# Performance work log

Hardware: AMD Instinct MI355X
Metric: run time of the kernel (lower is better)

Reference implementation:

```python
"""Hybrid decoder layer with parallel head groups (Hymba-style integration).

One layer computes:
  h  = RMSNorm(x)
  z  = h @ W_in, whose columns are split into
       [pool channels | MLA q-latent | MLA kv-latent | MLA rope key | memory-query]
  y  = concat(PoolMixer(z_pool), MLA(z_q, z_kv, z_kr), MemXAttn(z_mq, mem)) @ W_o
  x  = x + y
  x  = x + ConvGLU(RMSNorm(x))

Inputs:  x (BATCH, SEQ, D_MODEL), mem (BATCH, MEM_LEN, D_MODEL), per-layer weights
         stacked with a leading DEPTH axis.
Output:  (BATCH, SEQ, D_MODEL)
"""
import math
import jax, jax.numpy as jnp
from jax import lax

D_MODEL = 2048
BATCH = 4
SEQ = 8192
DEPTH = 1

MEM_LEN = 256
D_MIX = D_MODEL
POOL_WIDTH = D_MIX // 4
POOL_WINDOWS = (2, 4, 8, 16)
POOL_GROUPS = len(POOL_WINDOWS)
POOL_GROUP_DIM = POOL_WIDTH // POOL_GROUPS
MLA_V_DIM = 128
MLA_HEADS = (D_MIX // 2) // MLA_V_DIM
MLA_NOPE_DIM = 128
MLA_ROPE_DIM = 64
MLA_QK_DIM = MLA_NOPE_DIM + MLA_ROPE_DIM
Q_LORA_RANK = 512
KV_LORA_RANK = 256
X_HEADS = 4
X_WIDTH = D_MIX // 4
X_HEAD_DIM = X_WIDTH // X_HEADS
D_FF = 5632
CONV_WIDTH = 3
ROPE_THETA = 10000.0
NORM_EPS = 1e-6
Q_BLOCK = 128

IN_COLS = POOL_WIDTH + Q_LORA_RANK + KV_LORA_RANK + MLA_ROPE_DIM + X_WIDTH
IN_SPLITS = (
    POOL_WIDTH,
    POOL_WIDTH + Q_LORA_RANK,
    POOL_WIDTH + Q_LORA_RANK + KV_LORA_RANK,
    POOL_WIDTH + Q_LORA_RANK + KV_LORA_RANK + MLA_ROPE_DIM,
)


def rms_norm(x, g):
    xf = x.astype(jnp.float32)
    y = xf * lax.rsqrt(jnp.mean(xf * xf, axis=-1, keepdims=True) + NORM_EPS)
    return (y * g.astype(jnp.float32)).astype(x.dtype)


def apply_rope(x, pos):
    half = x.shape[-1] // 2
    inv_freq = 1.0 / (ROPE_THETA ** (jnp.arange(half, dtype=jnp.float32) / half))
    ang = pos.astype(jnp.float32)[:, None] * inv_freq[None, :]
    cos = jnp.cos(ang)[None, :, None, :]
    sin = jnp.sin(ang)[None, :, None, :]
    xf = x.astype(jnp.float32)
    x1, x2 = xf[..., :half], xf[..., half:]
    return jnp.concatenate([x1 * cos - x2 * sin, x2 * cos + x1 * sin], axis=-1).astype(x.dtype)


def pool_mixer(p, w_pool, pool_scale):
    B, S, _ = p.shape
    pf = p.astype(jnp.float32).reshape(B, S, POOL_GROUPS, POOL_GROUP_DIM)
    csum = jnp.cumsum(pf, axis=1)
    t = jnp.arange(S)
    outs = []
    for gi, w in enumerate(POOL_WINDOWS):
        cg = csum[:, :, gi]
        lag = jnp.pad(cg, ((0, 0), (w, 0), (0, 0)))[:, :S]
        cnt = jnp.minimum(t + 1, w).astype(jnp.float32)[None, :, None]
        outs.append((cg - lag) / cnt - pf[:, :, gi])
    d = jnp.stack(outs, axis=2).astype(p.dtype)
    y = jnp.einsum('bsgc,gcd->bsgd', d, w_pool).reshape(B, S, POOL_WIDTH)
    return y * pool_scale


def causal_attention_blocks(q, k, v):
    B, S, H, D = q.shape
    Dv = v.shape[-1]
    nb = S // Q_BLOCK
    scale = 1.0 / math.sqrt(D)
    qb = q.reshape(B, nb, Q_BLOCK, H, D).transpose(1, 0, 2, 3, 4)
    kpos = jnp.arange(S)

    def one_block(args):
        qblk, i = args
        qpos = i * Q_BLOCK + jnp.arange(Q_BLOCK)
        s = jnp.einsum('bqhd,bkhd->bhqk', qblk, k).astype(jnp.float32) * scale
        mask = kpos[None, :] <= qpos[:, None]
        s = jnp.where(mask[None, None], s, -jnp.inf)
        pr = jax.nn.softmax(s, axis=-1).astype(v.dtype)
        return jnp.einsum('bhqk,bkhd->bqhd', pr, v)

    o = lax.map(one_block, (qb, jnp.arange(nb)))
    return o.transpose(1, 0, 2, 3, 4).reshape(B, S, H, Dv)


def mla_mixer(q_lat, kv_lat, k_rope, pos, g_q_lat, w_q_up, g_kv_lat, w_kv_up, g_q_mla, g_k_mla):
    B, S, _ = q_lat.shape
    q = (rms_norm(q_lat, g_q_lat) @ w_q_up).reshape(B, S, MLA_HEADS, MLA_QK_DIM)
    kv = (rms_norm(kv_lat, g_kv_lat) @ w_kv_up).reshape(B, S, MLA_HEADS, MLA_NOPE_DIM + MLA_V_DIM)
    k_nope, v = kv[..., :MLA_NOPE_DIM], kv[..., MLA_NOPE_DIM:]
    k_r = jnp.broadcast_to(k_rope[:, :, None, :], (B, S, MLA_HEADS, MLA_ROPE_DIM))
    k = jnp.concatenate([k_nope, k_r], axis=-1)
    q = rms_norm(q, g_q_mla)
    k = rms_norm(k, g_k_mla)
    q = jnp.concatenate([q[..., :MLA_NOPE_DIM], apply_rope(q[..., MLA_NOPE_DIM:], pos)], axis=-1)
    k = jnp.concatenate([k[..., :MLA_NOPE_DIM], apply_rope(k[..., MLA_NOPE_DIM:], pos)], axis=-1)
    o = causal_attention_blocks(q, k, v)
    return o.reshape(B, S, MLA_HEADS * MLA_V_DIM)


def memory_cross_attention(xq, mem, g_mem, w_mem_kv, g_q_x, g_k_x):
    B, S, _ = xq.shape
    M = mem.shape[1]
    q = rms_norm(xq.reshape(B, S, X_HEADS, X_HEAD_DIM), g_q_x)
    mkv = rms_norm(mem, g_mem) @ w_mem_kv
    k = rms_norm(mkv[..., :X_WIDTH].reshape(B, M, X_HEADS, X_HEAD_DIM), g_k_x)
    v = mkv[..., X_WIDTH:].reshape(B, M, X_HEADS, X_HEAD_DIM)
    s = jnp.einsum('bshd,bmhd->bhsm', q, k).astype(jnp.float32) * (1.0 / math.sqrt(X_HEAD_DIM))
    pr = jax.nn.softmax(s, axis=-1).astype(v.dtype)
    o = jnp.einsum('bhsm,bmhd->bshd', pr, v)
    return o.reshape(B, S, X_WIDTH)


def conv_glu_ffn(h, w_gate, w_up, conv_w, conv_b, w_down):
    S = h.shape[1]
    g = h @ w_gate
    gp = jnp.pad(g, ((0, 0), (CONV_WIDTH - 1, 0), (0, 0)))
    gc = conv_b
    for j in range(CONV_WIDTH):
        gc = gc + conv_w[j] * gp[:, j:j + S]
    return (jax.nn.silu(gc) * (h @ w_up)) @ w_down


def setup_inputs(seed: int = 0) -> dict:
    key = jax.random.key(seed)
    ks = jax.random.split(key, 24)
    f32 = jnp.float32
    L = DEPTH

    def nrm(k, shape, scale):
        return jax.random.normal(k, shape, f32) * scale

    def gain(k, n):
        return 1.0 + 0.02 * jax.random.normal(k, (L, n), f32)

    return {
        "x": nrm(ks[0], (BATCH, SEQ, D_MODEL), 1.0),
        "mem": nrm(ks[1], (BATCH, MEM_LEN, D_MODEL), 1.0),
        "g_mix": gain(ks[2], D_MODEL),
        "w_in": nrm(ks[3], (L, D_MODEL, IN_COLS), D_MODEL ** -0.5),
        "g_q_lat": gain(ks[4], Q_LORA_RANK),
        "w_q_up": nrm(ks[5], (L, Q_LORA_RANK, MLA_HEADS * MLA_QK_DIM), Q_LORA_RANK ** -0.5),
        "g_kv_lat": gain(ks[6], KV_LORA_RANK),
        "w_kv_up": nrm(ks[7], (L, KV_LORA_RANK, MLA_HEADS * (MLA_NOPE_DIM + MLA_V_DIM)), KV_LORA_RANK ** -0.5),
        "g_q_mla": gain(ks[8], MLA_QK_DIM),
        "g_k_mla": gain(ks[9], MLA_QK_DIM),
        "w_pool": nrm(ks[10], (L, POOL_GROUPS, POOL_GROUP_DIM, POOL_GROUP_DIM), POOL_GROUP_DIM ** -0.5),
        "pool_scale": 1.0 + 0.1 * jax.random.normal(ks[11], (L, POOL_WIDTH), f32),
        "g_mem": gain(ks[12], D_MODEL),
        "w_mem_kv": nrm(ks[13], (L, D_MODEL, 2 * X_WIDTH), D_MODEL ** -0.5),
        "g_q_x": gain(ks[14], X_HEAD_DIM),
        "g_k_x": gain(ks[15], X_HEAD_DIM),
        "w_o": nrm(ks[16], (L, D_MIX, D_MODEL), D_MIX ** -0.5),
        "g_ffn": gain(ks[17], D_MODEL),
        "w_gate": nrm(ks[18], (L, D_MODEL, D_FF), D_MODEL ** -0.5),
        "w_up": nrm(ks[19], (L, D_MODEL, D_FF), D_MODEL ** -0.5),
        "conv_w": nrm(ks[20], (L, CONV_WIDTH, D_FF), CONV_WIDTH ** -0.5),
        "conv_b": nrm(ks[21], (L, D_FF), 0.01),
        "w_down": nrm(ks[22], (L, D_FF, D_MODEL), D_FF ** -0.5),
    }


def reference(x, mem, g_mix, w_in, g_q_lat, w_q_up, g_kv_lat, w_kv_up, g_q_mla, g_k_mla,
              w_pool, pool_scale, g_mem, w_mem_kv, g_q_x, g_k_x, w_o, g_ffn,
              w_gate, w_up, conv_w, conv_b, w_down):
    S = x.shape[1]
    pos = jnp.arange(S)
    for l in range(DEPTH):
        h = rms_norm(x, g_mix[l])
        z = h @ w_in[l]
        z_pool, z_q, z_kv, z_kr, z_mq = jnp.split(z, IN_SPLITS, axis=-1)
        y_pool = pool_mixer(z_pool, w_pool[l], pool_scale[l])
        y_mla = mla_mixer(z_q, z_kv, z_kr, pos, g_q_lat[l], w_q_up[l], g_kv_lat[l],
                          w_kv_up[l], g_q_mla[l], g_k_mla[l])
        y_mem = memory_cross_attention(z_mq, mem, g_mem[l], w_mem_kv[l], g_q_x[l], g_k_x[l])
        x = x + jnp.concatenate([y_pool, y_mla, y_mem], axis=-1) @ w_o[l]
        x = x + conv_glu_ffn(rms_norm(x, g_ffn[l]), w_gate[l], w_up[l], conv_w[l], conv_b[l], w_down[l])
    return x
```

## Files before the change

kernel.hip:

```cpp
#include <hip/hip_runtime.h>
#include <hip/hip_cooperative_groups.h>
#include <cstdio>
#include <cstdint>
#include <cmath>
namespace cg = cooperative_groups;

#ifndef MK_SPLIT
#define MK_SPLIT 0
#endif

constexpr int NB = 4, SEQ = 8192, T = NB * SEQ, DM = 2048, MEML = 256, MROWS = NB * MEML;
constexpr int ZC = 2048;
constexpr int C_POOL = 0, C_Q = 512, C_KV = 1024, C_KR = 1280, C_MQ = 1344, IN_COLS = 1856;
constexpr int DFF = 5632;
constexpr float EPS = 1e-6f;
constexpr int NPHASE = 11;

#define LAS __attribute__((address_space(3)))
typedef unsigned short bf16_t;
typedef short bf16x8 __attribute__((ext_vector_type(8)));
typedef short s16x4 __attribute__((ext_vector_type(4)));
typedef float f32x4 __attribute__((ext_vector_type(4)));
typedef float f32x16 __attribute__((ext_vector_type(16)));
typedef unsigned u32x4 __attribute__((ext_vector_type(4)));
typedef unsigned u32x2 __attribute__((ext_vector_type(2)));

constexpr size_t MiB = 1u << 20;
constexpr size_t WS_SS = 1 * MiB;
constexpr size_t WS_SSQQ = 1 * MiB + 256 * 1024, WS_SSQKV = 1 * MiB + 512 * 1024;
constexpr size_t WS_WIN = 2 * MiB, WS_WQ = 10 * MiB, WS_WKV = 12 * MiB, WS_WPOOL = 13 * MiB, WS_WMEM = 14 * MiB, WS_WO = 18 * MiB;
constexpr size_t WS_WG = 26 * MiB, WS_WU = 48 * MiB, WS_WD = 70 * MiB, WS_MEMN = 92 * MiB, WS_MKV = 96 * MiB, WS_MKF = 98 * MiB, WS_ROPE = 99 * MiB;
constexpr size_t WS_XN = 128 * MiB, WS_Z = 256 * MiB, WS_DP = 384 * MiB, WS_QN = 416 * MiB, WS_KVN = 448 * MiB, WS_XQ = 464 * MiB;
constexpr size_t WS_QR = 496 * MiB, WS_KVR = 592 * MiB, WS_KF = 720 * MiB, WS_Y = 816 * MiB;
constexpr size_t WS_QF = 128 * MiB;
constexpr size_t WS_H2 = 128 * MiB, WS_G = 256 * MiB, WS_ACT = 608 * MiB, WS_END = 960 * MiB;

constexpr int LDS_BYTES = 147456;

struct Params {
    const float* in[23];
    float* out;
    unsigned char* ws;
    float inv_freq[32];
    int ph_lo, ph_hi;
};

__device__ __forceinline__ unsigned f2bf(float f) { unsigned u = __builtin_bit_cast(unsigned, f); return (u + 0x7fffu + ((u >> 16) & 1u)) >> 16; }
__device__ __forceinline__ unsigned cvt_pk_bf16(float lo, float hi) { unsigned r; asm volatile("v_cvt_pk_bf16_f32 %0, %1, %2" : "=v"(r) : "v"(lo), "v"(hi)); return r; }
__device__ __forceinline__ unsigned pk2(float lo, float hi) { return cvt_pk_bf16(lo, hi); }
__device__ __forceinline__ float bflo(unsigned w) { return __uint_as_float(w << 16); }
__device__ __forceinline__ float bfhi(unsigned w) { return __uint_as_float(w & 0xffff0000u); }
__device__ __forceinline__ void unpack8(u32x4 w, float* f) {
    f[0] = bflo(w.x); f[1] = bfhi(w.x); f[2] = bflo(w.y); f[3] = bfhi(w.y); f[4] = bflo(w.z); f[5] = bfhi(w.z); f[6] = bflo(w.w); f[7] = bfhi(w.w);
}
__device__ __forceinline__ u32x4 pack8f(const float* f) { u32x4 w; w.x = pk2(f[0], f[1]); w.y = pk2(f[2], f[3]); w.z = pk2(f[4], f[5]); w.w = pk2(f[6], f[7]); return w; }
__device__ __forceinline__ float wave_sum(float v) {
#pragma unroll
    for (int o = 1; o < 64; o <<= 1) v += __shfl_xor(v, o);
    return v;
}
#define LDS_WAIT() asm volatile("s_waitcnt lgkmcnt(0)" ::: "memory")

namespace pg8 {
constexpr int BM = 256, BK = 64, HALF = 128, HTB = HALF * BK * 2, STAGE_BYTES = 8 * HTB, NXCD = 8, WGM = 8;
__device__ __forceinline__ int lds_byte(int r, int c) { const int st = (r >> 4) * 2 + (c >> 5), rr = r & 15, cc = c & 31, ob = rr * 64 + cc * 2; return st * 1024 + (ob ^ (((ob >> 9) & 1) << 5)); }
__device__ __forceinline__ void stage_rc(int b, int& R, int& C) { const int st = b / 1024, sb = b % 1024, swz = sb ^ (((sb >> 9) & 1) << 5); R = (st >> 1) * 16 + swz / 64; C = (st & 1) * 32 + (swz % 64) / 2; }
__device__ __forceinline__ int perm32(int rho) { const int n = rho >> 4, i = rho & 15; return 8 * (i >> 2) + 4 * n + (i & 3); }

struct Unit { int pm, pn; };
struct Gemm { const bf16_t* A; const bf16_t* Bt; int M, N, K, lda; };

struct StaticOrder {
    int nM, nN, nwg, G, c;
    __device__ void init(int M, int N, int G_, int c_) { nM = M / BM; nN = N / BM; nwg = nM * nN; G = G_; c = c_; }
    __device__ bool next(int i, Unit& u) const {
        const long L = (long)i * G + c; if (L >= nwg) return false;
        int wgid = (int)L; { const int q = nwg / NXCD, r = nwg % NXCD, xcd = wgid % NXCD, off = wgid / NXCD; wgid = (xcd < r ? xcd * (q + 1) : r * (q + 1) + (xcd - r) * q) + off; }
        const int nig = WGM * nN, gid = wgid / nig, fm = gid * WGM, gsz = (nM - fm) < WGM ? (nM - fm) : WGM;
        u.pm = fm + ((wgid % nig) % gsz); u.pn = (wgid % nig) / gsz; return true;
    }
};

struct EpiBf16 {
    static constexpr bool PERM = true, POST = false;
    bf16_t* O; int ldc;
    __device__ __forceinline__ void operator()(const f32x4 (&acc)[2][2][4][2], const Unit& u, int wr, int wc, int fr, int fq) const {
        const int row0 = u.pm * BM + wr * 64 + fr, col0 = u.pn * BM + wc * 32 + 8 * fq;
#pragma unroll
        for (int ai = 0; ai < 2; ++ai)
#pragma unroll
            for (int m = 0; m < 4; ++m) { bf16_t* rowp = O + (size_t)(row0 + ai * HALF + m * 16) * ldc + col0;
#pragma unroll
                for (int bj = 0; bj < 2; ++bj) { const f32x4 v0 = acc[ai][bj][m][0], v1 = acc[ai][bj][m][1];
                    u32x4 w; w.x = cvt_pk_bf16(v0[0], v0[1]); w.y = cvt_pk_bf16(v0[2], v0[3]); w.z = cvt_pk_bf16(v1[0], v1[1]); w.w = cvt_pk_bf16(v1[2], v1[3]);
                    *(u32x4*)(rowp + bj * HALF) = w; } }
    }
};
struct EpiResF32 {
    static constexpr bool PERM = false, POST = false;
    const float* base; float* out; int ldc;
    __device__ __forceinline__ void operator()(const f32x4 (&acc)[2][2][4][2], const Unit& u, int wr, int wc, int fr, int fq) const {
        const int row0 = u.pm * BM + wr * 64 + fr, col0 = u.pn * BM + wc * 32 + 4 * fq;
#pragma unroll
        for (int ai = 0; ai < 2; ++ai)
#pragma unroll
            for (int m = 0; m < 4; ++m) { const size_t off = (size_t)(row0 + ai * HALF + m * 16) * ldc + col0;
                f32x4 bs[2][2];
#pragma unroll
                for (int bj = 0; bj < 2; ++bj)
#pragma unroll
                    for (int n = 0; n < 2; ++n) bs[bj][n] = *(const f32x4*)(base + off + bj * HALF + n * 16);
#pragma unroll
                for (int bj = 0; bj < 2; ++bj)
#pragma unroll
                    for (int n = 0; n < 2; ++n) *(f32x4*)(out + off + bj * HALF + n * 16) = bs[bj][n] + acc[ai][bj][m][n];
                if (m & 1) asm volatile("" ::: "memory"); }
    }
};
struct EpiResNorm {
    static constexpr bool PERM = true, POST = false;
    const float* base; float* out; const float* g; bf16_t* H; float* ss; int ldc;
    __device__ __forceinline__ void operator()(const f32x4 (&acc)[2][2][4][2], const Unit& u, int wr, int wc, int fr, int fq) const {
        const int row0 = u.pm * BM + wr * 64 + fr, col0 = u.pn * BM + wc * 32 + 8 * fq;
        f32x4 gv[2][2];
#pragma unroll
        for (int bj = 0; bj < 2; ++bj)
#pragma unroll
            for (int n = 0; n < 2; ++n) gv[bj][n] = *(const f32x4*)(g + col0 + bj * HALF + 4 * n);
#pragma unroll
        for (int ai = 0; ai < 2; ++ai)
#pragma unroll
            for (int m = 0; m < 4; ++m) { const int row = row0 + ai * HALF + m * 16; const size_t off = (size_t)row * ldc + col0;
                f32x4 x[2][2]; float s = 0.f;
#pragma unroll
                for (int bj = 0; bj < 2; ++bj)
#pragma unroll
                    for (int n = 0; n < 2; ++n) x[bj][n] = *(const f32x4*)(base + off + bj * HALF + 4 * n);
#pragma unroll
                for (int bj = 0; bj < 2; ++bj) {
#pragma unroll
                    for (int n = 0; n < 2; ++n) { x[bj][n] = x[bj][n] + acc[ai][bj][m][n]; *(f32x4*)(out + off + bj * HALF + 4 * n) = x[bj][n];
                        s += (x[bj][n][0] * x[bj][n][0] + x[bj][n][1] * x[bj][n][1]) + (x[bj][n][2] * x[bj][n][2] + x[bj][n][3] * x[bj][n][3]); }
                    const f32x4 h0 = x[bj][0] * gv[bj][0], h1 = x[bj][1] * gv[bj][1];
                    u32x4 w; w.x = cvt_pk_bf16(h0[0], h0[1]); w.y = cvt_pk_bf16(h0[2], h0[3]); w.z = cvt_pk_bf16(h1[0], h1[1]); w.w = cvt_pk_bf16(h1[2], h1[3]);
                    *(u32x4*)(H + off + bj * HALF) = w; }
                s += __shfl_xor(s, 16); s += __shfl_xor(s, 32);
                if (fq == 0) atomicAdd(ss + row, s);
                if (m & 1) asm volatile("" ::: "memory"); }
    }
};
struct EpiBf16Rs {
    static constexpr bool PERM = true, POST = false;
    bf16_t* O; int ldc; const float* ss; float inv_n;
    __device__ __forceinline__ void operator()(const f32x4 (&acc)[2][2][4][2], const Unit& u, int wr, int wc, int fr, int fq) const {
        const int row0 = u.pm * BM + wr * 64 + fr, col0 = u.pn * BM + wc * 32 + 8 * fq;
#pragma unroll
        for (int ai = 0; ai < 2; ++ai)
#pragma unroll
            for (int m = 0; m < 4; ++m) { const int row = row0 + ai * HALF + m * 16; bf16_t* rowp = O + (size_t)row * ldc + col0;
                const float rs = __builtin_amdgcn_rsqf(ss[row] * inv_n + EPS);
#pragma unroll
                for (int bj = 0; bj < 2; ++bj) { const f32x4 v0 = acc[ai][bj][m][0] * rs, v1 = acc[ai][bj][m][1] * rs;
                    u32x4 w; w.x = cvt_pk_bf16(v0[0], v0[1]); w.y = cvt_pk_bf16(v0[2], v0[3]); w.z = cvt_pk_bf16(v1[0], v1[1]); w.w = cvt_pk_bf16(v1[2], v1[3]);
                    *(u32x4*)(rowp + bj * HALF) = w; } }
    }
};
struct EpiKv {
    static constexpr bool PERM = true, POST = true;
    unsigned char* wsb; const float* gk;
    static constexpr int ldc = 2048; static constexpr float inv_n = 1.f / 256;
#define O ((bf16_t*)(wsb + WS_KVR))
#define ss ((const float*)(wsb + WS_SSQKV))
#define Z ((const bf16_t*)(wsb + WS_Z))
#define rt ((const float2*)(wsb + WS_ROPE))
#define KF ((bf16_t*)(wsb + WS_KF))
    __device__ __forceinline__ void operator()(const f32x4 (&acc)[2][2][4][2], const Unit& u, int wr, int wc, int fr, int fq) const {
        const int row0 = u.pm * BM + wr * 64 + fr, col0 = u.pn * BM + wc * 32 + 8 * fq;
#pragma unroll
// ... 507 lines not shown
}
__device__ __forceinline__ void xcd_barrier(const XcdBarrier& b) {
    asm volatile("s_waitcnt vmcnt(0)" ::: "memory");
    __syncthreads();
    if (threadIdx.x == 0) {
        unsigned* bar = b.bar;
        __builtin_amdgcn_s_waitcnt(0);
        unsigned nloc = b.st[0], nx = b.st[1];
        if (nloc == 0u) { xcd_barrier_complete(bar, b.x, nloc, nx); b.st[0] = nloc; b.st[1] = nx; }
        const unsigned old = xb_add(&bar[XB_XSUB(b.x)], 1u);
        const unsigned gen = old / nloc;
        if (old + 1u == (gen + 1u) * nloc) {
            __builtin_amdgcn_fence(__ATOMIC_RELEASE, "agent");
            asm volatile("s_waitcnt vmcnt(0)" ::: "memory");
            const unsigned og = xb_add(&bar[XB_TOP], 1u);
            const unsigned tg = og / nx;
            if (og + 1u == (tg + 1u) * nx) xb_add(&bar[XB_TOPGEN], 1u);
            else XB_SPIN(xb_ld(&bar[XB_TOPGEN]) == tg, bar);
            __builtin_amdgcn_fence(__ATOMIC_ACQUIRE, "agent");
            xb_add(&bar[XB_XGEN(b.x)], 1u);
            asm volatile("s_waitcnt vmcnt(0)" ::: "memory");
        } else {
            XB_SPIN(xb_ld(&bar[XB_XGEN(b.x)]) == gen, bar);
            __builtin_amdgcn_fence(__ATOMIC_ACQUIRE, "agent");
            asm volatile("s_waitcnt vmcnt(0)" ::: "memory");
        }
    }
    __syncthreads();
}

struct Frame {
    LAS unsigned char* lds;
    int tid, lane, wave, vcu, G;
};

__device__ __forceinline__ void p0_transpose_item(const float* W, int K, int N, bf16_t* WT, LAS float* scr, int item, int lane, const float* gk = nullptr) {
    const int nblk = N / 32, kb = item / nblk, nb = item % nblk, k0 = 64 * kb, n0 = 32 * nb;
    float tv_[32];
#pragma unroll
    for (int i = 0; i < 32; ++i) tv_[i] = W[(size_t)(k0 + 2 * i + (lane >> 5)) * N + n0 + (lane & 31)];
    if (gk) {
#pragma unroll
        for (int i = 0; i < 32; ++i) tv_[i] *= gk[k0 + 2 * i + (lane >> 5)]; }
#pragma unroll
    for (int i = 0; i < 32; ++i) scr[(2 * i + (lane >> 5)) * 33 + (lane & 31)] = tv_[i];
    LDS_WAIT(); asm volatile("" ::: "memory");
    const int c = lane & 7;
#pragma unroll
    for (int j = 0; j < 4; ++j) { const int n = (lane >> 3) + 8 * j; const LAS float* s = scr + (8 * c) * 33 + n;
        u32x4 o; o.x = pk2(s[0 * 33], s[1 * 33]); o.y = pk2(s[2 * 33], s[3 * 33]); o.z = pk2(s[4 * 33], s[5 * 33]); o.w = pk2(s[6 * 33], s[7 * 33]);
        *(u32x4*)(WT + (size_t)(n0 + n) * K + k0 + 8 * c) = o; }
    LDS_WAIT(); asm volatile("" ::: "memory");
}
__device__ __forceinline__ void rms_row_2048(const float* xrow, const float* g, bf16_t* orow, int lane) {
    const f32x4* xr = (const f32x4*)xrow + lane; const f32x4* gr = (const f32x4*)g + lane;
    f32x4 v[8]; float s = 0.f;
#pragma unroll
    for (int j = 0; j < 8; ++j) { v[j] = xr[64 * j]; s += (v[j].x * v[j].x + v[j].y * v[j].y) + (v[j].z * v[j].z + v[j].w * v[j].w); }
    const float rstd = __builtin_amdgcn_rsqf(wave_sum(s) * (1.f / DM) + EPS);
    u32x2* o8 = (u32x2*)orow + lane;
#pragma unroll
    for (int j = 0; j < 8; ++j) { const f32x4 gg = gr[64 * j]; u32x2 w; w.x = pk2(v[j].x * rstd * gg.x, v[j].y * rstd * gg.y); w.y = pk2(v[j].z * rstd * gg.z, v[j].w * rstd * gg.w); o8[64 * j] = w; }
}

__device__ __forceinline__ void rms_row2_2048(const float* xa, const float* xb, const float* g, bf16_t* oa, bf16_t* ob, int lane) {
    const f32x4* ra = (const f32x4*)xa + lane; const f32x4* rb = (const f32x4*)xb + lane; const f32x4* gr = (const f32x4*)g + lane;
    f32x4 va[8], vb[8]; float sa = 0.f, sb = 0.f;
#pragma unroll
    for (int j = 0; j < 8; ++j) { va[j] = ra[64 * j]; vb[j] = rb[64 * j]; }
#pragma unroll
    for (int j = 0; j < 8; ++j) { sa += (va[j].x * va[j].x + va[j].y * va[j].y) + (va[j].z * va[j].z + va[j].w * va[j].w); sb += (vb[j].x * vb[j].x + vb[j].y * vb[j].y) + (vb[j].z * vb[j].z + vb[j].w * vb[j].w); }
    const float rsa = __builtin_amdgcn_rsqf(wave_sum(sa) * (1.f / DM) + EPS), rsb = __builtin_amdgcn_rsqf(wave_sum(sb) * (1.f / DM) + EPS);
    u32x2* o8a = (u32x2*)oa + lane; u32x2* o8b = (u32x2*)ob + lane;
#pragma unroll
    for (int j = 0; j < 8; ++j) { const f32x4 gg = gr[64 * j]; u32x2 w;
        w.x = pk2(va[j].x * rsa * gg.x, va[j].y * rsa * gg.y); w.y = pk2(va[j].z * rsa * gg.z, va[j].w * rsa * gg.w); o8a[64 * j] = w;
        w.x = pk2(vb[j].x * rsb * gg.x, vb[j].y * rsb * gg.y); w.y = pk2(vb[j].z * rsb * gg.z, vb[j].w * rsb * gg.w); o8b[64 * j] = w; }
}
#define O ((bf16_t*)(wsb + WS_KVR))
#define Z ((const bf16_t*)(wsb + WS_Z))
#define rt ((const float2*)(wsb + WS_ROPE))
#define KF ((bf16_t*)(wsb + WS_KF))
__device__ __forceinline__ void kv_post(unsigned char* wsb, const float* gk, const pg8::Unit& u, int tid_in) {
    int tid = tid_in; asm volatile("" : "+v"(tid));
    const int j = tid & 7, h = u.pn;
    float g[24];
#pragma unroll
    for (int c = 0; c < 3; ++c)
#pragma unroll
        for (int e = 0; e < 8; ++e) g[c * 8 + e] = gk[c * 64 + j * 8 + e];
    u32x4 w[4][3]; f32x4 rr[4][4];
#pragma unroll
    for (int ps = 0; ps < 4; ++ps) { const int row = u.pm * 256 + (tid >> 3) + 64 * ps; const int pos = row & (SEQ - 1);
        const bf16_t* kp = O + (size_t)row * 2048 + h * 256 + j * 8;
        w[ps][0] = *(const u32x4*)kp; w[ps][1] = *(const u32x4*)(kp + 64); w[ps][2] = *(const u32x4*)(Z + (size_t)row * ZC + C_KR + j * 8);
        const f32x4* r4 = (const f32x4*)(rt + (size_t)pos * 32 + (j & 3) * 8);
#pragma unroll
        for (int e = 0; e < 4; ++e) rr[ps][e] = r4[e]; }
#pragma unroll
    for (int ps = 0; ps < 4; ++ps) { const int row = u.pm * 256 + (tid >> 3) + 64 * ps;
        float v[24], cs[8], sn[8];
#pragma unroll
        for (int e = 0; e < 4; ++e) { const f32x4 t = rr[ps][e]; cs[2 * e] = t.x; sn[2 * e] = t.y; cs[2 * e + 1] = t.z; sn[2 * e + 1] = t.w; }
        unpack8(w[ps][0], v); unpack8(w[ps][1], v + 8); unpack8(w[ps][2], v + 16);
        float s2 = 0.f;
#pragma unroll
        for (int e = 0; e < 24; ++e) s2 += v[e] * v[e];
        s2 += __shfl_xor(s2, 1); s2 += __shfl_xor(s2, 2); s2 += __shfl_xor(s2, 4);
        const float rstd = __builtin_amdgcn_rsqf(s2 * (1.f / 192) + EPS);
#pragma unroll
        for (int e = 0; e < 24; ++e) v[e] = v[e] * rstd * g[e];
#pragma unroll
        for (int e = 0; e < 8; ++e) { const float own = v[16 + e], oth = __shfl_xor(own, 4);
            v[16 + e] = (j < 4) ? (own * cs[e] - oth * sn[e]) : (own * cs[e] + oth * sn[e]); }
        bf16_t* op = KF + (size_t)row * 1536 + h * 192 + j * 8;
        *(u32x4*)op = pack8f(v); *(u32x4*)(op + 64) = pack8f(v + 8); *(u32x4*)(op + 128) = pack8f(v + 16); }
}
#undef O
#undef Z
#undef rt
#undef KF
enum { I_X = 0, I_MEM, I_GMIX, I_WIN, I_GQLAT, I_WQUP, I_GKVLAT, I_WKVUP, I_GQMLA, I_GKMLA, I_WPOOL, I_PSCALE, I_GMEM, I_WMEMKV, I_GQX, I_GKX, I_WO, I_GFFN,
       I_WGATE, I_WUP, I_CONVW, I_CONVB, I_WDOWN };

__device__ __forceinline__ void phase0(const Params& p, Frame& F) {
    unsigned char* ws = p.ws;
    LAS float* scr = (LAS float*)(F.lds + F.wave * 16384);
    const int gw = F.vcu * 8 + F.wave, NGW = F.G * 8, lane = F.lane;
    constexpr int N_IN = (DM / 64) * (IN_COLS / 32), N_Q = (512 / 64) * (1536 / 32), N_KV = (256 / 64) * (2048 / 32), N_MEM = (DM / 64) * (1024 / 32),
                  N_O = (DM / 64) * (DM / 32), N_G = (DM / 64) * (DFF / 32), N_D = (DFF / 64) * (DM / 32);
    constexpr int NITEMS = N_IN + N_Q + N_KV + N_MEM + N_O + 2 * N_G + N_D;
    for (int it = gw; it < NITEMS; it += NGW) {
        int r = it;
        if (r < N_IN) { p0_transpose_item(p.in[I_WIN], DM, IN_COLS, (bf16_t*)(ws + WS_WIN), scr, r, lane); continue; } r -= N_IN;
        if (r < N_Q) { p0_transpose_item(p.in[I_WQUP], 512, 1536, (bf16_t*)(ws + WS_WQ), scr, r, lane, p.in[I_GQLAT]); continue; } r -= N_Q;
        if (r < N_KV) { p0_transpose_item(p.in[I_WKVUP], 256, 2048, (bf16_t*)(ws + WS_WKV), scr, r, lane, p.in[I_GKVLAT]); continue; } r -= N_KV;
        if (r < N_MEM) { p0_transpose_item(p.in[I_WMEMKV], DM, 1024, (bf16_t*)(ws + WS_WMEM), scr, r, lane); continue; } r -= N_MEM;
        if (r < N_O) { p0_transpose_item(p.in[I_WO], DM, DM, (bf16_t*)(ws + WS_WO), scr, r, lane); continue; } r -= N_O;
        if (r < N_G) { p0_transpose_item(p.in[I_WGATE], DM, DFF, (bf16_t*)(ws + WS_WG), scr, r, lane); continue; } r -= N_G;
        if (r < N_G) { p0_transpose_item(p.in[I_WUP], DM, DFF, (bf16_t*)(ws + WS_WU), scr, r, lane); continue; } r -= N_G;
        p0_transpose_item(p.in[I_WDOWN], DFF, DM, (bf16_t*)(ws + WS_WD), scr, r, lane);
    }
    { bf16_t* wt = (bf16_t*)(ws + WS_WIN) + (size_t)IN_COLS * DM; const int n16 = (ZC - IN_COLS) * DM * 2 / 16; const u32x4 z = {0u, 0u, 0u, 0u};
      for (int i = gw * 64 + lane; i < n16; i += NGW * 64) ((u32x4*)wt)[i] = z; }
    { bf16_t* wt = (bf16_t*)(ws + WS_WPOOL); const float* wp = p.in[I_WPOOL]; const float* sc = p.in[I_PSCALE];
      for (int i = gw * 64 + lane; i < 512 * 512; i += NGW * 64) { const int n = i >> 9, k = i & 511; float v = 0.f;
          if ((n >> 7) == (k >> 7)) v = wp[(size_t)(n >> 7) * 16384 + (k & 127) * 128 + (n & 127)] * sc[n];
          wt[i] = (bf16_t)f2bf(v); } }
    { float* ss = (float*)(ws + WS_SS); for (int i = gw * 64 + lane; i < T; i += NGW * 64) ss[i] = 0.f; }
    { float2* rt = (float2*)(ws + WS_ROPE);
      for (int i = gw * 64 + lane; i < SEQ * 32; i += NGW * 64) { const int pos = i >> 5, k = i & 31; const float ang = (float)pos * p.inv_freq[k];
          float s, c; sincosf(ang, &s, &c); rt[i] = make_float2(c, s); } }
    for (int m = gw; m < T; m += 2 * NGW) { const int m2 = (m + NGW < T) ? m + NGW : m;
        rms_row2_2048(p.in[I_X] + (size_t)m * DM, p.in[I_X] + (size_t)m2 * DM, p.in[I_GMIX], (bf16_t*)(ws + WS_XN) + (size_t)m * DM, (bf16_t*)(ws + WS_XN) + (size_t)m2 * DM, lane); }
    for (int m = gw; m < MROWS; m += NGW) rms_row_2048(p.in[I_MEM] + (size_t)m * DM, p.in[I_GMEM], (bf16_t*)(ws + WS_MEMN) + (size_t)m * DM, lane);
}

__device__ __forceinline__ void phase2(const Params& p, Frame& F) {
    unsigned char* ws = p.ws; const int lane = F.lane;
    const bool split = F.G >= 64; const int gw = (split ? (int)blockIdx.x - 16 : (int)blockIdx.x) * 8 + F.wave, NGW = (split ? F.G - 16 : F.G) * 8;
    const bf16_t* Z = (const bf16_t*)(ws + WS_Z);
    float gq[8], gkv[8], gx[8];
#pragma unroll
    for (int e = 0; e < 8; ++e) { gq[e] = p.in[I_GQLAT][lane * 8 + e]; gkv[e] = p.in[I_GKVLAT][(lane & 31) * 8 + e]; gx[e] = p.in[I_GQX][(lane & 15) * 8 + e]; }
    for (int m = gw; m < T; m += NGW) {
        const bf16_t* zr = Z + (size_t)m * ZC; const int tt = m & (SEQ - 1);
        const int w = 2 << (lane >> 4); const int cnt = (tt + 1) < w ? (tt + 1) : w;
        u32x4 wr_[16];
#pragma unroll
        for (int j = 0; j < 16; ++j) wr_[j] = *(const u32x4*)(zr - (size_t)(j < cnt ? j : 0) * ZC + lane * 8);
        const u32x4 wq = *(const u32x4*)(zr + C_Q + lane * 8), wkv = *(const u32x4*)(zr + C_KV + (lane & 31) * 8);
        { float s[8], self[8], f[8];
          unpack8(wr_[0], self);
#pragma unroll
          for (int e = 0; e < 8; ++e) s[e] = self[e];
#pragma unroll
          for (int j = 1; j < 16; ++j) { unpack8(wr_[j], f); const float on = j < cnt ? 1.f : 0.f;
#pragma unroll
              for (int e = 0; e < 8; ++e) s[e] = fmaf(on, f[e], s[e]); }
          const float ic = __builtin_amdgcn_rcpf((float)cnt);
#pragma unroll
          for (int e = 0; e < 8; ++e) f[e] = s[e] * ic - self[e];
          *(u32x4*)((bf16_t*)(ws + WS_DP) + (size_t)m * 512 + lane * 8) = pack8f(f); }
        { float v[8]; unpack8(wq, v); float ss = 0.f;
#pragma unroll
          for (int e = 0; e < 8; ++e) ss += v[e] * v[e];
          const float sq = wave_sum(ss); if (lane == 0) ((float*)(ws + WS_SSQQ))[m] = sq; }
        { float v[8]; unpack8(wkv, v); float ss = 0.f;
#pragma unroll
          for (int e = 0; e < 8; ++e) ss += v[e] * v[e];
          if (lane >= 32) ss = 0.f;
          const float sq = wave_sum(ss); if (lane == 0) ((float*)(ws + WS_SSQKV))[m] = sq; }
    }
}

__device__ __forceinline__ void phase4(const Params& p, Frame& F) {
    unsigned char* ws = p.ws; const int gw = F.vcu * 8 + F.wave, NGW = F.G * 8, lane = F.lane;
    {
    float gkx[8];
#pragma unroll
    for (int e = 0; e < 8; ++e) gkx[e] = p.in[I_GKX][(lane & 15) * 8 + e];
    for (int m = gw; m < MROWS; m += NGW) {
        float v[8]; unpack8(*(const u32x4*)((const bf16_t*)(ws + WS_MKV) + (size_t)m * 1024 + lane * 8), v); float ss = 0.f;
#pragma unroll
        for (int e = 0; e < 8; ++e) ss += v[e] * v[e];
        ss += __shfl_xor(ss, 1); ss += __shfl_xor(ss, 2); ss += __shfl_xor(ss, 4); ss += __shfl_xor(ss, 8);
        const float rstd = __builtin_amdgcn_rsqf(ss * (1.f / 128) + EPS);
#pragma unroll
        for (int e = 0; e < 8; ++e) v[e] = v[e] * rstd * gkx[e];
        *(u32x4*)((bf16_t*)(ws + WS_MKF) + (size_t)m * 512 + lane * 8) = pack8f(v);
    }
    }
    const int head = lane >> 3, j = lane & 7;
    float gq[24], gk[24];
#pragma unroll
    for (int c = 0; c < 3; ++c)
#pragma unroll
        for (int e = 0; e < 8; ++e) { gq[c * 8 + e] = p.in[I_GQMLA][c * 64 + j * 8 + e]; gk[c * 8 + e] = p.in[I_GKMLA][c * 64 + j * 8 + e]; }
    const float2* rt = (const float2*)(ws + WS_ROPE);
    const bf16_t* Z = (const bf16_t*)(ws + WS_Z);
    for (int m0 = gw; m0 < T; m0 += 2 * NGW) {
        f32x4 rr_[2][4]; u32x4 wk_[2][3]; int mm_[2];
#pragma unroll
        for (int u = 0; u < 2; ++u) { const int m = (m0 + u * NGW < T) ? m0 + u * NGW : m0; mm_[u] = m; const int pos = m & (SEQ - 1);
            const f32x4* r4 = (const f32x4*)(rt + (size_t)pos * 32 + (j & 3) * 8);
#pragma unroll
            for (int e = 0; e < 4; ++e) rr_[u][e] = r4[e];
            const bf16_t* kp = (const bf16_t*)(ws + WS_KVR) + (size_t)m * 2048 + head * 256 + j * 8;
            wk_[u][0] = *(const u32x4*)kp; wk_[u][1] = *(const u32x4*)(kp + 64); wk_[u][2] = *(const u32x4*)(Z + (size_t)m * ZC + C_KR + j * 8); }
#pragma unroll
        for (int u = 0; u < 2; ++u) { const int m = mm_[u];
            if (u == 1 && m0 + NGW >= T) break;
            float cs[8], sn[8];
#pragma unroll
            for (int e = 0; e < 4; ++e) { const f32x4 q = rr_[u][e]; cs[2 * e] = q.x; sn[2 * e] = q.y; cs[2 * e + 1] = q.z; sn[2 * e + 1] = q.w; }
#pragma unroll
            for (int which = 1; which < 2; ++which) {
                float v[24];
                { unpack8(wk_[u][0], v); unpack8(wk_[u][1], v + 8); unpack8(wk_[u][2], v + 16); }
                float ss = 0.f;
#pragma unroll
                for (int e = 0; e < 24; ++e) ss += v[e] * v[e];
                ss += __shfl_xor(ss, 1); ss += __shfl_xor(ss, 2); ss += __shfl_xor(ss, 4);
                const float rstd = __builtin_amdgcn_rsqf(ss * (1.f / 192) + EPS);
#pragma unroll
                for (int e = 0; e < 24; ++e) v[e] = v[e] * rstd * (which == 0 ? gq[e] : gk[e]);
#pragma unroll
                for (int e = 0; e < 8; ++e) { const float own = v[16 + e], oth = __shfl_xor(own, 4);
                    v[16 + e] = (j < 4) ? (own * cs[e] - oth * sn[e]) : (own * cs[e] + oth * sn[e]); }
                bf16_t* op = (which == 0) ? ((bf16_t*)(ws + WS_QF) + (size_t)m * 1536 + head * 192 + j * 8) : ((bf16_t*)(ws + WS_KF) + (size_t)m * 1536 + head * 192 + j * 8);
                *(u32x4*)op = pack8f(v); *(u32x4*)(op + 64) = pack8f(v + 8); *(u32x4*)(op + 128) = pack8f(v + 16);
            }
        }
    }
}

#ifndef MLA_DQK
#define MLA_DQK 192
#endif
typedef att::Cfg<MLA_DQK, 1536, 1536, 2048, 2048> CfgMLA;
typedef att::Cfg<128, 2048, 512, 1024, 2048> CfgX;
__device__ __forceinline__ att::BlockRef mla_ref(unsigned char* ws, int L, int pass) {
    const int bh = L >> 4, x = L & 15, b = bh >> 3, h = bh & 7; const int qb = pass ? 31 - x : x;
    att::BlockRef r; const size_t row0 = (size_t)b * SEQ;
    r.Q = (const bf16_t*)(ws + WS_QR) + (row0 + (size_t)qb * 256) * 1536 + h * 192;
    r.K = (const bf16_t*)(ws + WS_KF) + row0 * 1536 + h * 192;
    r.V = (const bf16_t*)(ws + WS_KVR) + row0 * 2048 + h * 256 + 128;
    r.O = (bf16_t*)(ws + WS_Y) + (row0 + (size_t)qb * 256) * 2048 + 512 + h * 128;
    r.P0 = qb * 256; return r;
}
__device__ __forceinline__ att::BlockRef x_ref(unsigned char* ws, int L) {
    const int qb = L & 31, hx = (L >> 5) & 3, b = L >> 7;
    att::BlockRef r; const size_t row0 = (size_t)b * SEQ + (size_t)qb * 256;
    r.Q = (const bf16_t*)(ws + WS_Z) + row0 * ZC + C_MQ + hx * 128;
    r.K = (const bf16_t*)(ws + WS_MKF) + (size_t)b * MEML * 512 + hx * 128;
    r.V = (const bf16_t*)(ws + WS_MKV) + (size_t)b * MEML * 1024 + 512 + hx * 128;
    r.O = (bf16_t*)(ws + WS_Y) + row0 * 2048 + 1536 + hx * 128;
    r.P0 = MEML; return r;
}
__device__ __forceinline__ void phase5(const Params& p, Frame& F, char* lds) {
    unsigned char* ws = p.ws;
    {
        att::Seam<CfgMLA> S;
        const int total = 512; int L = F.vcu, pass = 0;
        if (L < total) {
            att::BlockRef cur = mla_ref(ws, L, 0);
            att::prime<CfgMLA>(cur, lds, S);
            for (;;) {
                int Ln = L, passn = pass + 1; bool last = false;
                if (pass == 1) { passn = 0; if (L + F.G < total) Ln = L + F.G; else last = true; }
                const att::BlockRef nxt = last ? cur : mla_ref(ws, Ln, passn);
                att::block<CfgMLA>(cur, nxt, SEQ, lds, S, p.in[I_GQMLA], (const float2*)(ws + WS_ROPE));
                if (last) break;
                cur = nxt; L = Ln; pass = passn;
            }
        }
    }
    {
        att::Seam<CfgX> S;
        const int total = 512; int L = F.vcu;
        if (L < total) {
            att::BlockRef cur = x_ref(ws, L);
            att::prime<CfgX>(cur, lds, S);
            for (;;) {
                const bool last = !(L + F.G < total); const int Ln = last ? L : L + F.G;
                const att::BlockRef nxt = last ? cur : x_ref(ws, Ln);
                att::block<CfgX>(cur, nxt, MEML, lds, S, p.in[I_GQX], nullptr);
                if (last) break;
                cur = nxt; L = Ln;
            }
        }
    }
}

template <int PH> __device__ __forceinline__ void run_phase(const Params& p, Frame& F, unsigned char* lds) {
    unsigned char* ws = p.ws; typedef pg8::StaticOrder SO;
    if constexpr (PH == 0) { phase0(p, F); }
    if constexpr (PH == 1) {
        { pg8::Gemm g{(const bf16_t*)(ws + WS_XN), (const bf16_t*)(ws + WS_WIN), T, ZC, DM, DM}; SO S; S.init(T, ZC, F.G, (int)blockIdx.x);
          pg8::EpiBf16 E{(bf16_t*)(ws + WS_Z), ZC}; pg8::gemm_phase(F.lds, g, S, E); }
    }
    if constexpr (PH == 2) {
        if (F.G >= 64 && blockIdx.x < 16) {
        { pg8::Gemm g{(const bf16_t*)(ws + WS_MEMN), (const bf16_t*)(ws + WS_WMEM), MROWS, 1024, DM, DM}; SO S; S.init(MROWS, 1024, F.G, (int)blockIdx.x);
          pg8::EpiBf16 E{(bf16_t*)(ws + WS_MKV), 1024}; pg8::gemm_phase(F.lds, g, S, E); }
        } else phase2(p, F);
    }
    if constexpr (PH == 3) {
        {
            const int gw = F.vcu * 8 + F.wave, NGW = F.G * 8, lane = F.lane; float gkx[8];
#pragma unroll
            for (int e = 0; e < 8; ++e) gkx[e] = p.in[I_GKX][(lane & 15) * 8 + e];
            for (int m = gw; m < MROWS; m += NGW) {
                float v[8]; unpack8(*(const u32x4*)((const bf16_t*)(ws + WS_MKV) + (size_t)m * 1024 + lane * 8), v); float s2 = 0.f;
#pragma unroll
                for (int e = 0; e < 8; ++e) s2 += v[e] * v[e];
                s2 += __shfl_xor(s2, 1); s2 += __shfl_xor(s2, 2); s2 += __shfl_xor(s2, 4); s2 += __shfl_xor(s2, 8);
                const float rstd = __builtin_amdgcn_rsqf(s2 * (1.f / 128) + EPS);
#pragma unroll
                for (int e = 0; e < 8; ++e) v[e] = v[e] * rstd * gkx[e];
                *(u32x4*)((bf16_t*)(ws + WS_MKF) + (size_t)m * 512 + lane * 8) = pack8f(v);
            }
        }
        { pg8::Gemm g{(const bf16_t*)(ws + WS_Z) + C_Q, (const bf16_t*)(ws + WS_WQ), T, 1536, 512, ZC}; SO S; S.init(T, 1536, F.G, (int)blockIdx.x);
          pg8::EpiBf16Rs E{(bf16_t*)(ws + WS_QR), 1536, (const float*)(ws + WS_SSQQ), 1.f / 512}; pg8::gemm_phase(F.lds, g, S, E); }
        { pg8::Gemm g{(const bf16_t*)(ws + WS_Z) + C_KV, (const bf16_t*)(ws + WS_WKV), T, 2048, 256, ZC}; SO S; S.init(T, 2048, F.G, (int)blockIdx.x);
          pg8::EpiBf16Rs E{(bf16_t*)(ws + WS_KVR), 2048, (const float*)(ws + WS_SSQKV), 1.f / 256}; pg8::gemm_phase(F.lds, g, S, E);
          pg8::Unit u; for (int i = 0; S.next(i, u); ++i) kv_post(ws, p.in[I_GKMLA], u, F.tid); }
        { pg8::Gemm g{(const bf16_t*)(ws + WS_DP), (const bf16_t*)(ws + WS_WPOOL), T, 512, 512, 512}; SO S; S.init(T, 512, F.G, (int)blockIdx.x);
          pg8::EpiBf16 E{(bf16_t*)(ws + WS_Y), 2048}; pg8::gemm_phase(F.lds, g, S, E); }
    }
    if constexpr (PH == 4) { }
    if constexpr (PH == 5) { phase5(p, F, (char*)lds); }
    if constexpr (PH == 6) {
        pg8::Gemm g{(const bf16_t*)(ws + WS_Y), (const bf16_t*)(ws + WS_WO), T, DM, DM, DM}; SO S; S.init(T, DM, F.G, (int)blockIdx.x);
        pg8::EpiResNorm E{p.in[I_X], p.out, p.in[I_GFFN], (bf16_t*)(ws + WS_H2), (float*)(ws + WS_SS), DM}; pg8::gemm_phase(F.lds, g, S, E);
    }
    if constexpr (PH == 8) {
        pg8::Gemm g{(const bf16_t*)(ws + WS_H2), (const bf16_t*)(ws + WS_WG), T, DFF, DM, DM}; SO S; S.init(T, DFF, F.G, (int)blockIdx.x);
        pg8::EpiBf16Rs E{(bf16_t*)(ws + WS_G), DFF, (const float*)(ws + WS_SS), 1.f / DM}; pg8::gemm_phase(F.lds, g, S, E);
    }
    if constexpr (PH == 9) {
        pg8::Gemm g{(const bf16_t*)(ws + WS_H2), (const bf16_t*)(ws + WS_WU), T, DFF, DM, DM}; SO S; S.init(T, DFF, F.G, (int)blockIdx.x);
        pg8::EpiGlu E{(const bf16_t*)(ws + WS_G), p.in[I_CONVW], p.in[I_CONVB], (bf16_t*)(ws + WS_ACT), (const float*)(ws + WS_SS)}; pg8::gemm_phase(F.lds, g, S, E);
    }
    if constexpr (PH == 10) {
        pg8::Gemm g{(const bf16_t*)(ws + WS_ACT), (const bf16_t*)(ws + WS_WD), T, DM, DFF, DFF}; SO S; S.init(T, DM, F.G, (int)blockIdx.x);
        pg8::EpiResF32 E{p.out, p.out, DM}; pg8::gemm_phase(F.lds, g, S, E);
    }
}

__global__ void __launch_bounds__(512, 2) mk_fwd(Params p) {
    extern __shared__ __attribute__((aligned(16))) unsigned char lds[];
    Frame F;
    F.lds = (LAS unsigned char*)lds;
    F.tid = threadIdx.x; F.lane = F.tid & 63; F.wave = __builtin_amdgcn_readfirstlane(F.tid >> 6);
    F.G = gridDim.x; { const int bx = blockIdx.x; F.vcu = (F.G % 8 == 0) ? (bx % 8) * (F.G / 8) + bx / 8 : bx; }
    unsigned char* ws = p.ws;
    const int lo = p.ph_lo, hi = p.ph_hi;
    volatile LAS unsigned* MISC = (volatile LAS unsigned*)(F.lds + 131072 + 320);
    if (F.tid < 32) MISC[F.tid] = 0u;
    __syncthreads();
    XcdBarrier bar = xcd_barrier_post((unsigned*)ws, MISC + 8);
#ifndef PH_MASK
#define PH_MASK 0x7ff
#endif
#define IN(k) (((PH_MASK >> (k)) & 1) && lo <= (k) && (k) < hi)
#define SEAM(k) do { if (IN(k) && IN((k) + 1)) xcd_barrier(bar); } while (0)
    if (lo < 0) { __threadfence(); cg::this_grid().sync(); }
#ifndef DUP_MASK
#define DUP_MASK 0
#endif
#define PHASE(k) do { if (IN(k)) { run_phase<k>(p, F, lds); if ((DUP_MASK >> (k)) & 1) { xcd_barrier(bar); run_phase<k>(p, F, lds); } } SEAM(k); } while (0)
    PHASE(0); PHASE(1); PHASE(2); PHASE(3); PHASE(5); PHASE(6); PHASE(8); PHASE(9);
    if (IN(10)) run_phase<10>(p, F, lds);
#undef PHASE
#undef IN
#undef SEAM
}

extern "C" void kernel_launch(void* const* d_in, const int* in_sizes, int n_in, void* d_out, int out_size, void* d_ws, size_t ws_size, hipStream_t stream) {
    static int grid = 0;
    if (grid == 0) {
// ... 26 lines not shown
```

Baseline: 3.837 ms.

## Fuse q/kv latent sum-of-squares into input GEMM epilogue; simplify kv_post loop

Computes the per-row sum of squares for the MLA q-latent and kv-latent columns inside the input-projection GEMM epilogue using atomics, and drops the separate reads and wave reductions in phase 2. Phase 0 now zeroes the two accumulation buffers. kv_post is rewritten as a non-unrolled loop that loads gains per iteration, to reduce register pressure. The atomics add contention and rounding-order nondeterminism. The sums now come from the fp32 accumulators rather than the rounded bf16 values.

```diff
diff --git a/kernel.hip b/kernel.hip
--- a/kernel.hip
+++ b/kernel.hip
@@ -94,6 +94,24 @@
                 for (int bj = 0; bj < 2; ++bj) { const f32x4 v0 = acc[ai][bj][m][0], v1 = acc[ai][bj][m][1];
                     u32x4 w; w.x = cvt_pk_bf16(v0[0], v0[1]); w.y = cvt_pk_bf16(v0[2], v0[3]); w.z = cvt_pk_bf16(v1[0], v1[1]); w.w = cvt_pk_bf16(v1[2], v1[3]);
                     *(u32x4*)(rowp + bj * HALF) = w; } }
+    }
+};
+struct EpiZ {
+    static constexpr bool PERM = true, POST = false;
+    bf16_t* O; int ldc; float* ssq; float* sskv;
+    __device__ __forceinline__ void operator()(const f32x4 (&acc)[2][2][4][2], const Unit& u, int wr, int wc, int fr, int fq) const {
+        const int row0 = u.pm * BM + wr * 64 + fr, col0 = u.pn * BM + wc * 32 + 8 * fq;
+        float* sb = (u.pn == 2 || u.pn == 3) ? ssq : (u.pn == 4 ? sskv : nullptr);
+#pragma unroll
+        for (int ai = 0; ai < 2; ++ai)
+#pragma unroll
+            for (int m = 0; m < 4; ++m) { const int row = row0 + ai * HALF + m * 16; bf16_t* rowp = O + (size_t)row * ldc + col0; float s2 = 0.f;
+#pragma unroll
+                for (int bj = 0; bj < 2; ++bj) { const f32x4 v0 = acc[ai][bj][m][0], v1 = acc[ai][bj][m][1];
+                    s2 += (v0[0] * v0[0] + v0[1] * v0[1]) + (v0[2] * v0[2] + v0[3] * v0[3]) + (v1[0] * v1[0] + v1[1] * v1[1]) + (v1[2] * v1[2] + v1[3] * v1[3]);
+                    u32x4 w; w.x = cvt_pk_bf16(v0[0], v0[1]); w.y = cvt_pk_bf16(v0[2], v0[3]); w.z = cvt_pk_bf16(v1[0], v1[1]); w.w = cvt_pk_bf16(v1[2], v1[3]);
+                    *(u32x4*)(rowp + bj * HALF) = w; }
+                if (sb) { s2 += __shfl_xor(s2, 16); s2 += __shfl_xor(s2, 32); if (fq == 0) atomicAdd(sb + row, s2); } }
     }
 };
 struct EpiResF32 {
@@ -767,40 +785,34 @@
 #define rt ((const float2*)(wsb + WS_ROPE))
 #define KF ((bf16_t*)(wsb + WS_KF))
 __device__ __forceinline__ void kv_post(unsigned char* wsb, const float* gk, const pg8::Unit& u, int tid_in) {
-    int tid = tid_in; asm volatile("" : "+v"(tid));
-    const int j = tid & 7, h = u.pn;
-    float g[24];
-#pragma unroll
-    for (int c = 0; c < 3; ++c)
-#pragma unroll
-        for (int e = 0; e < 8; ++e) g[c * 8 + e] = gk[c * 64 + j * 8 + e];
-    u32x4 w[4][3]; f32x4 rr[4][4];
-#pragma unroll
-    for (int ps = 0; ps < 4; ++ps) { const int row = u.pm * 256 + (tid >> 3) + 64 * ps; const int pos = row & (SEQ - 1);
-        const bf16_t* kp = O + (size_t)row * 2048 + h * 256 + j * 8;
-        w[ps][0] = *(const u32x4*)kp; w[ps][1] = *(const u32x4*)(kp + 64); w[ps][2] = *(const u32x4*)(Z + (size_t)row * ZC + C_KR + j * 8);
-        const f32x4* r4 = (const f32x4*)(rt + (size_t)pos * 32 + (j & 3) * 8);
-#pragma unroll
-        for (int e = 0; e < 4; ++e) rr[ps][e] = r4[e]; }
-#pragma unroll
-    for (int ps = 0; ps < 4; ++ps) { const int row = u.pm * 256 + (tid >> 3) + 64 * ps;
-        float v[24], cs[8], sn[8];
-#pragma unroll
-        for (int e = 0; e < 4; ++e) { const f32x4 t = rr[ps][e]; cs[2 * e] = t.x; sn[2 * e] = t.y; cs[2 * e + 1] = t.z; sn[2 * e + 1] = t.w; }
-        unpack8(w[ps][0], v); unpack8(w[ps][1], v + 8); unpack8(w[ps][2], v + 16);
-        float s2 = 0.f;
-#pragma unroll
-        for (int e = 0; e < 24; ++e) s2 += v[e] * v[e];
-        s2 += __shfl_xor(s2, 1); s2 += __shfl_xor(s2, 2); s2 += __shfl_xor(s2, 4);
-        const float rstd = __builtin_amdgcn_rsqf(s2 * (1.f / 192) + EPS);
-#pragma unroll
-        for (int e = 0; e < 24; ++e) v[e] = v[e] * rstd * g[e];
-#pragma unroll
-        for (int e = 0; e < 8; ++e) { const float own = v[16 + e], oth = __shfl_xor(own, 4);
-            v[16 + e] = (j < 4) ? (own * cs[e] - oth * sn[e]) : (own * cs[e] + oth * sn[e]); }
-        bf16_t* op = KF + (size_t)row * 1536 + h * 192 + j * 8;
-        *(u32x4*)op = pack8f(v); *(u32x4*)(op + 64) = pack8f(v + 8); *(u32x4*)(op + 128) = pack8f(v + 16); }
-}
+        int tid = tid_in; asm volatile("" : "+v"(tid));
+        const int j = tid & 7, h = u.pn;
+#pragma unroll 1
+        for (int ps = 0; ps < 4; ++ps) {
+            const int row = u.pm * 256 + (tid >> 3) + 64 * ps; const int pos = row & (SEQ - 1);
+            const bf16_t* kp = O + (size_t)row * 2048 + h * 256 + j * 8;
+            const u32x4 w0 = *(const u32x4*)kp, w1 = *(const u32x4*)(kp + 64), w2 = *(const u32x4*)(Z + (size_t)row * ZC + C_KR + j * 8);
+            const f32x4* r4 = (const f32x4*)(rt + (size_t)pos * 32 + (j & 3) * 8);
+            const f32x4 r0 = r4[0], r1 = r4[1], r2 = r4[2], r3 = r4[3];
+            float v[24];
+            unpack8(w0, v); unpack8(w1, v + 8); unpack8(w2, v + 16);
+            float s2 = 0.f;
+#pragma unroll
+            for (int e = 0; e < 24; ++e) s2 += v[e] * v[e];
+            s2 += __shfl_xor(s2, 1); s2 += __shfl_xor(s2, 2); s2 += __shfl_xor(s2, 4);
+            const float rstd = __builtin_amdgcn_rsqf(s2 * (1.f / 192) + EPS);
+#pragma unroll
+            for (int c = 0; c < 3; ++c) { const f32x4 ga = *(const f32x4*)(gk + c * 64 + j * 8), gb = *(const f32x4*)(gk + c * 64 + j * 8 + 4);
+                v[c * 8 + 0] *= rstd * ga.x; v[c * 8 + 1] *= rstd * ga.y; v[c * 8 + 2] *= rstd * ga.z; v[c * 8 + 3] *= rstd * ga.w;
+                v[c * 8 + 4] *= rstd * gb.x; v[c * 8 + 5] *= rstd * gb.y; v[c * 8 + 6] *= rstd * gb.z; v[c * 8 + 7] *= rstd * gb.w; }
+            const float cs[8] = {r0.x, r0.z, r1.x, r1.z, r2.x, r2.z, r3.x, r3.z}, sn[8] = {r0.y, r0.w, r1.y, r1.w, r2.y, r2.w, r3.y, r3.w};
+#pragma unroll
+            for (int e = 0; e < 8; ++e) { const float own = v[16 + e], oth = __shfl_xor(own, 4);
+                v[16 + e] = (j < 4) ? (own * cs[e] - oth * sn[e]) : (own * cs[e] + oth * sn[e]); }
+            bf16_t* op = KF + (size_t)row * 1536 + h * 192 + j * 8;
+            *(u32x4*)op = pack8f(v); *(u32x4*)(op + 64) = pack8f(v + 8); *(u32x4*)(op + 128) = pack8f(v + 16);
+        }
+    }
 #undef O
 #undef Z
 #undef rt
@@ -832,7 +844,8 @@
       for (int i = gw * 64 + lane; i < 512 * 512; i += NGW * 64) { const int n = i >> 9, k = i & 511; float v = 0.f;
           if ((n >> 7) == (k >> 7)) v = wp[(size_t)(n >> 7) * 16384 + (k & 127) * 128 + (n & 127)] * sc[n];
           wt[i] = (bf16_t)f2bf(v); } }
-    { float* ss = (float*)(ws + WS_SS); for (int i = gw * 64 + lane; i < T; i += NGW * 64) ss[i] = 0.f; }
+    { float* ss = (float*)(ws + WS_SS); float* sq_ = (float*)(ws + WS_SSQQ); float* skv_ = (float*)(ws + WS_SSQKV);
+      for (int i = gw * 64 + lane; i < T; i += NGW * 64) { ss[i] = 0.f; sq_[i] = 0.f; skv_[i] = 0.f; } }
     { float2* rt = (float2*)(ws + WS_ROPE);
       for (int i = gw * 64 + lane; i < SEQ * 32; i += NGW * 64) { const int pos = i >> 5, k = i & 31; const float ang = (float)pos * p.inv_freq[k];
           float s, c; sincosf(ang, &s, &c); rt[i] = make_float2(c, s); } }
@@ -854,7 +867,6 @@
         u32x4 wr_[16];
 #pragma unroll
         for (int j = 0; j < 16; ++j) wr_[j] = *(const u32x4*)(zr - (size_t)(j < cnt ? j : 0) * ZC + lane * 8);
-        const u32x4 wq = *(const u32x4*)(zr + C_Q + lane * 8), wkv = *(const u32x4*)(zr + C_KV + (lane & 31) * 8);
         { float s[8], self[8], f[8];
           unpack8(wr_[0], self);
 #pragma unroll
@@ -867,15 +879,6 @@
 #pragma unroll
           for (int e = 0; e < 8; ++e) f[e] = s[e] * ic - self[e];
           *(u32x4*)((bf16_t*)(ws + WS_DP) + (size_t)m * 512 + lane * 8) = pack8f(f); }
-        { float v[8]; unpack8(wq, v); float ss = 0.f;
-#pragma unroll
-          for (int e = 0; e < 8; ++e) ss += v[e] * v[e];
-          const float sq = wave_sum(ss); if (lane == 0) ((float*)(ws + WS_SSQQ))[m] = sq; }
-        { float v[8]; unpack8(wkv, v); float ss = 0.f;
-#pragma unroll
-          for (int e = 0; e < 8; ++e) ss += v[e] * v[e];
-          if (lane >= 32) ss = 0.f;
-          const float sq = wave_sum(ss); if (lane == 0) ((float*)(ws + WS_SSQKV))[m] = sq; }
     }
 }
 
@@ -1003,7 +1006,7 @@
     if constexpr (PH == 0) { phase0(p, F); }
     if constexpr (PH == 1) {
         { pg8::Gemm g{(const bf16_t*)(ws + WS_XN), (const bf16_t*)(ws + WS_WIN), T, ZC, DM, DM}; SO S; S.init(T, ZC, F.G, (int)blockIdx.x);
-          pg8::EpiBf16 E{(bf16_t*)(ws + WS_Z), ZC}; pg8::gemm_phase(F.lds, g, S, E); }
+          pg8::EpiZ E{(bf16_t*)(ws + WS_Z), ZC, (float*)(ws + WS_SSQQ), (float*)(ws + WS_SSQKV)}; pg8::gemm_phase(F.lds, g, S, E); }
     }
     if constexpr (PH == 2) {
         if (F.G >= 64 && blockIdx.x < 16) {
```

After: 3.799 ms. Within noise of the previous version (-1.0%).
